# Performance work log

Hardware: AMD Instinct MI355X
Metric: run time of the kernel (lower is better)

The kernel has to match this reference:

```python
import math
import jax
import jax.numpy as jnp
from jax import lax
import numpy as np

D_MODEL = 1024
BATCH = 32
SEQ = 256
DEPTH = 4
DEC_BATCH = 8
DEC_SEQ = 2048
PAST_LEN = 512

GRID_W = 64
N_MIXERS = 3
LAYER_KIND = tuple(l % N_MIXERS for l in range(DEPTH))
LAYER_SLOT = tuple(LAYER_KIND[:l].count(LAYER_KIND[l]) for l in range(DEPTH))
N_DIFF = LAYER_KIND.count(0)
N_RET = LAYER_KIND.count(1)
N_HGRN = LAYER_KIND.count(2)

DA_HEADS = 8
DA_HEAD_DIM = 64
DA_V_DIM = 2 * DA_HEAD_DIM
DA_WIDTH = DA_HEADS * DA_V_DIM
DA_QK = 2 * DA_HEADS * DA_HEAD_DIM
DA_IN = 2 * DA_QK + 2 * DA_WIDTH
ROPE_BASE = 10000.0
Q_BLOCK = 128

RET_HEADS = 8
RET_DK = 128
RET_DV = 256
RET_WIDTH = RET_HEADS * RET_DV
RET_QK = RET_HEADS * RET_DK
RET_IN = 2 * RET_QK + 2 * RET_WIDTH

HG_HEADS = 8
HG_DK = 128
HG_DV = D_MODEL // HG_HEADS
HG_F = HG_HEADS * HG_DK
HG_WIDTH = HG_HEADS * HG_DV
HG_IN = 3 * HG_F + 2 * HG_WIDTH

CHUNK = 64
EPS = 1e-6


def rms_norm(x, gain=None):
    xf = x.astype(jnp.float32)
    y = xf * lax.rsqrt(jnp.mean(xf * xf, axis=-1, keepdims=True) + EPS)
    if gain is not None:
        y = y * gain.astype(jnp.float32)
    return y.astype(x.dtype)


def modulation(cvec, w, b):
    m = jax.nn.silu(cvec) @ w + b
    shift, scale, gate = jnp.split(m, 3, axis=-1)
    return shift[:, None, :], scale[:, None, :], gate[:, None, :]


def axial_rope(x):
    B, T, S, hd = x.shape
    rows = T // GRID_W
    row = jnp.repeat(jnp.arange(rows), GRID_W)
    col = jnp.broadcast_to(jnp.arange(GRID_W), (rows, GRID_W)).reshape(-1)
    n_pair = hd // 4
    inv = ROPE_BASE ** (-jnp.arange(n_pair, dtype=jnp.float32) / n_pair)
    ang = jnp.concatenate([row[:, None] * inv, col[:, None] * inv], axis=-1)
    cos = jnp.cos(ang)[None, :, None, :]
    sin = jnp.sin(ang)[None, :, None, :]
    xf = x.astype(jnp.float32).reshape(B, T, S, hd // 2, 2)
    x1, x2 = xf[..., 0], xf[..., 1]
    out = jnp.stack([x1 * cos - x2 * sin, x1 * sin + x2 * cos], axis=-1)
    return out.reshape(B, T, S, hd).astype(x.dtype)


def to_chunks(x):
    B, T = x.shape[:2]
    return jnp.moveaxis(x.reshape(B, T // CHUNK, CHUNK, *x.shape[2:]), 1, 0)


def from_chunks(x):
    n, B, C = x.shape[:3]
    return jnp.moveaxis(x, 0, 1).reshape(B, n * C, *x.shape[3:])


def diff_softmax_attend(q, k, v, lam):
    B, Tq, S, dh = q.shape
    H = S // 2
    nb = Tq // Q_BLOCK
    qb = jnp.moveaxis(q.reshape(B, nb, Q_BLOCK, S, dh), 1, 0)

    def block(qblk):
        s = jnp.einsum('bqsd,bksd->bsqk', qblk, k).astype(jnp.float32)
        p = jax.nn.softmax(s, axis=-1).reshape(B, H, 2, Q_BLOCK, -1)
        a = p[:, :, 0] - lam * p[:, :, 1]
        return jnp.einsum('bhqk,bkhe->bqhe', a.astype(v.dtype), v)

    o = lax.map(block, qb)
    return jnp.moveaxis(o, 0, 1).reshape(B, Tq, H, v.shape[-1])


def diff_attention(xn, w_in, w_out, lam_vec, sub_g, layer_idx, ctx_k=None, ctx_v=None):
    B, T, _ = xn.shape
    h = xn @ w_in
    q, k, v, g = jnp.split(h, [DA_QK, 2 * DA_QK, 2 * DA_QK + DA_WIDTH], axis=-1)
    q = q.reshape(B, T, 2 * DA_HEADS, DA_HEAD_DIM)
    k = k.reshape(B, T, 2 * DA_HEADS, DA_HEAD_DIM)
    v = v.reshape(B, T, DA_HEADS, DA_V_DIM)
    lam_init = 0.8 - 0.6 * math.exp(-0.3 * layer_idx)
    lf = lam_vec.astype(jnp.float32)
    lam = jnp.exp(jnp.sum(lf[0] * lf[1])) - jnp.exp(jnp.sum(lf[2] * lf[3])) + lam_init
    if ctx_k is None:
        keys, vals = k, v
    else:
        q = axial_rope(q)
        k = axial_rope(k)
        keys = jnp.concatenate([k, ctx_k.astype(k.dtype)], axis=1)
        vals = jnp.concatenate([v, ctx_v.astype(v.dtype)], axis=1)
    o = diff_softmax_attend(q * (DA_HEAD_DIM ** -0.5), keys, vals, lam)
    o = rms_norm(o, sub_g) * (1.0 - lam_init)
    y = (o.reshape(B, T, DA_WIDTH) * jax.nn.silu(g)) @ w_out
    return y, k, v


def retention_scan(q, k, v, log_g, s0):
    idx = jnp.arange(CHUNK, dtype=jnp.float32)
    diff = idx[:, None] - idx[None, :]
    causal = diff >= 0
    decay_mat = jnp.where(causal, jnp.exp(jnp.where(causal, diff, 0.0) * log_g[:, None, None]), 0.0)
    q_dec = jnp.exp((idx + 1.0)[:, None] * log_g[None, :])
    k_dec = jnp.exp((CHUNK - 1.0 - idx)[:, None] * log_g[None, :])
    chunk_dec = jnp.exp(CHUNK * log_g)[None, :, None, None]

    def step(S, inp):
        qc, kc, vc = inp
        sc = jnp.einsum('bthd,bshd->bhts', qc, kc) * decay_mat
        o = (jnp.einsum('bhts,bshe->bthe', sc, vc)
             + jnp.einsum('bthd,bhde->bthe', qc * q_dec[None, :, :, None], S))
        S = chunk_dec * S + jnp.einsum('bshd,bshe->bhde', kc * k_dec[None, :, :, None], vc)
        return S, o

    f32 = jnp.float32
    S, o = lax.scan(step, s0.astype(f32),
                    (to_chunks(q.astype(f32)), to_chunks(k.astype(f32)), to_chunks(v.astype(f32))))
    return from_chunks(o), S


def gla_scan(q, k, v, log_f, s0):
    idx = jnp.arange(CHUNK)
    causal = idx[:, None] >= idx[None, :]
    mid = CHUNK // 2

    def step(S, inp):
        qc, kc, vc, gc = inp
        b = lax.cumsum(gc, axis=1)
        ref = b[:, mid:mid + 1]
        sc = jnp.einsum('bthd,bshd->bhts', qc * jnp.exp(b - ref), kc * jnp.exp(ref - b))
        sc = jnp.where(causal, sc, 0.0)
        o = (jnp.einsum('bhts,bshe->bthe', sc, vc)
             + jnp.einsum('bthd,bhde->bthe', qc * jnp.exp(b), S))
        b_last = b[:, -1:]
        S = (jnp.exp(b_last[:, 0])[..., None] * S
             + jnp.einsum('bshd,bshe->bhde', kc * jnp.exp(b_last - b), vc))
        return S, o

    f32 = jnp.float32
    S, o = lax.scan(step, s0.astype(f32),
                    (to_chunks(q.astype(f32)), to_chunks(k.astype(f32)),
                     to_chunks(v.astype(f32)), to_chunks(log_f.astype(f32))))
    return from_chunks(o), S


def retention(xn, w_in, w_out, decay_param, s0=None):
    B, T, _ = xn.shape
    h = xn @ w_in
    q, k, v, g = jnp.split(h, [RET_QK, 2 * RET_QK, 2 * RET_QK + RET_WIDTH], axis=-1)
    q = q.reshape(B, T, RET_HEADS, RET_DK)
    k = k.reshape(B, T, RET_HEADS, RET_DK) * (RET_DK ** -0.5)
    v = v.reshape(B, T, RET_HEADS, RET_DV)
    log_g = jnp.log1p(-jnp.exp(decay_param.astype(jnp.float32)))
    if s0 is None:
        s0 = jnp.zeros((B, 2, RET_HEADS, RET_DK, RET_DV), jnp.float32)
    of, sf = retention_scan(q, k, v, log_g[0], s0[:, 0])
    ob, sb = retention_scan(q[:, ::-1], k[:, ::-1], v[:, ::-1], log_g[1], s0[:, 1])
    o = rms_norm(of + ob[:, ::-1]).astype(xn.dtype)
    y = (o.reshape(B, T, RET_WIDTH) * jax.nn.silu(g)) @ w_out
    return y, jnp.stack([sf, sb], axis=1)


def hgrn2(xn, w_in, w_out, lb_logits, norm_g, layer_idx, s0=None):
    B, T, _ = xn.shape
    h = xn @ w_in
    q, ff, fb, i, g = jnp.split(h, [HG_F, 2 * HG_F, 3 * HG_F, 3 * HG_F + HG_WIDTH], axis=-1)
    sm = jax.nn.softmax(lb_logits.astype(jnp.float32), axis=1)
    lb = lax.cumsum(sm, axis=1)[:, layer_idx] - sm[:, 0]

    def gates(fl, lbd):
        f = lbd + (1.0 - lbd) * jax.nn.sigmoid(fl.astype(jnp.float32))
        shp = (B, T, HG_HEADS, HG_DK)
        return jnp.log(f).reshape(shp), (1.0 - f).reshape(shp)

    q = jax.nn.silu(q).reshape(B, T, HG_HEADS, HG_DK)
    i = i.reshape(B, T, HG_HEADS, HG_DV)
    gf, kf = gates(ff, lb[0])
    gb, kb = gates(fb, lb[1])
    if s0 is None:
        s0 = jnp.zeros((B, 2, HG_HEADS, HG_DK, HG_DV), jnp.float32)
    of, sf = gla_scan(q, kf, i, gf, s0[:, 0])
    ob, sb = gla_scan(q[:, ::-1], kb[:, ::-1], i[:, ::-1], gb[:, ::-1], s0[:, 1])
    o = rms_norm(of + ob[:, ::-1], norm_g).astype(xn.dtype)
    y = (o.reshape(B, T, HG_WIDTH) * jax.nn.silu(g)) @ w_out
    return y, jnp.stack([sf, sb], axis=1)


def setup_inputs(seed: int = 0) -> dict:
    key = jax.random.key(seed)
    ks = jax.random.split(key, 24)
    f32 = jnp.float32
    D = D_MODEL

    def nrm(k, shape, s):
        return jax.random.normal(k, shape, f32) * s

    ret_base = jnp.asarray(np.log(2.0 ** (-5.0 - np.arange(RET_HEADS))), dtype=f32)
    return {
        'x_prompt': nrm(ks[0], (BATCH, SEQ, D), 1.0),
        'x_sample': nrm(ks[1], (DEC_BATCH, DEC_SEQ, D), 1.0),
        'cache_k': nrm(ks[2], (DEC_BATCH, N_DIFF, PAST_LEN, 2 * DA_HEADS, DA_HEAD_DIM), 1.0),
        'cache_v': nrm(ks[3], (DEC_BATCH, N_DIFF, PAST_LEN, DA_HEADS, DA_V_DIM), 1.0),
        'state_ret': nrm(ks[4], (DEC_BATCH, N_RET, 2, RET_HEADS, RET_DK, RET_DV), 0.5),
        'state_hgrn': nrm(ks[5], (DEC_BATCH, N_HGRN, 2, HG_HEADS, HG_DK, HG_DV), 0.5),
        'c': nrm(ks[6], (DEC_BATCH, D), 1.0),
        'c_ctx': nrm(ks[7], (D,), 1.0),
        'w_mod': nrm(ks[8], (DEPTH, D, 3 * D), 0.5 * D ** -0.5),
        'b_mod': nrm(ks[9], (DEPTH, 3 * D), 0.02),
        'g_pre': 1.0 + nrm(ks[10], (DEPTH, D), 0.05),
        'g_post': 1.0 + nrm(ks[11], (DEPTH, D), 0.05),
        'da_w_in': nrm(ks[12], (N_DIFF, D, DA_IN), D ** -0.5),
        'da_w_out': nrm(ks[13], (N_DIFF, DA_WIDTH, D), DA_WIDTH ** -0.5),
        'da_lambda': nrm(ks[14], (N_DIFF, 4, DA_HEAD_DIM), 0.1),
        'da_subln': 1.0 + nrm(ks[15], (N_DIFF, DA_V_DIM), 0.05),
        'ret_w_in': nrm(ks[16], (N_RET, D, RET_IN), D ** -0.5),
        'ret_w_out': nrm(ks[17], (N_RET, RET_WIDTH, D), RET_WIDTH ** -0.5),
        'ret_decay': ret_base + nrm(ks[18], (N_RET, 2, RET_HEADS), 0.05),
        'hg_w_in': nrm(ks[19], (N_HGRN, D, HG_IN), D ** -0.5),
        'hg_w_out': nrm(ks[20], (N_HGRN, HG_WIDTH, D), HG_WIDTH ** -0.5),
        'hg_lb': nrm(ks[21], (2, DEPTH, HG_F), 0.1),
        'hg_norm': 1.0 + nrm(ks[22], (N_HGRN, HG_DV), 0.05),
    }


def reference(x_prompt, x_sample, cache_k, cache_v, state_ret, state_hgrn, c, c_ctx,
              w_mod, b_mod, g_pre, g_post,
              da_w_in, da_w_out, da_lambda, da_subln,
              ret_w_in, ret_w_out, ret_decay,
              hg_w_in, hg_w_out, hg_lb, hg_norm):
    xp, xs = x_prompt, x_sample
    new_k, new_v, new_r, new_h = [], [], [], []
    for l in range(DEPTH):
        kind = LAYER_KIND[l]
        j = LAYER_SLOT[l]
        sh_p, sc_p, ga_p = modulation(c_ctx[None, :], w_mod[l], b_mod[l])
        sh_s, sc_s, ga_s = modulation(c, w_mod[l], b_mod[l])
        hp = rms_norm(xp, g_pre[l]) * (1.0 + sc_p) + sh_p
        hs = rms_norm(xs, g_pre[l]) * (1.0 + sc_s) + sh_s
        if kind == 0:
            yp, kp, vp = diff_attention(hp, da_w_in[j], da_w_out[j], da_lambda[j], da_subln[j], l)
            ys, _, _ = diff_attention(hs, da_w_in[j], da_w_out[j], da_lambda[j], da_subln[j], l,
                                      cache_k[:, j], cache_v[:, j])
            new_k.append(kp)
            new_v.append(vp)
        elif kind == 1:
# ... rest of the reference not shown
```

## Files before the change

kernel.hip:

```cpp
#include <hip/hip_runtime.h>
#include <hip/hip_cooperative_groups.h>
#include <cstdint>
#include <cstdio>
namespace cg = cooperative_groups;

#ifndef ONE_LAUNCH
#define ONE_LAUNCH 1
#endif

typedef unsigned short bf16_t;
typedef short bf16x8 __attribute__((ext_vector_type(8)));
typedef float f32x4 __attribute__((ext_vector_type(4)));

#define NTHR 512
#define HTID ((int)(threadIdx.x & 255))
#define HALFID ((int)(threadIdx.x >> 8))
#define VBID ((int)(blockIdx.x * 2 + (threadIdx.x >> 8)))
#define VGDIM ((int)(gridDim.x * 2))
#define HALF_LDS 74816
#define MIB ((size_t)1 << 20)
#define NPH 23
#define LDS_BYTES (2 * HALF_LDS)
#define LDS_SLOT 74752
#define MISC_CTR (MISC_ROPE + 524288)
// ... 304 lines not shown
        const uint2 pk = make_uint2(pack2(v[0], v[1]), pack2(v[2], v[3]));
        if (smp) {
          *(uint2*)(R0 + 64 * MIB / 2 + ((size_t)b * 2560 + t) * 1024 + c) = pk;
        } else {
          *(f32x4*)(p.out + OUT_CK + ((size_t)((b * 2 + slot) * 256 + t)) * 1024 + c) = v;
          *(uint2*)(R0 + 48 * MIB / 2 + (size_t)m * 1024 + c) = pk;
        }
      }
    } else {
      *(uint2*)(R0 + 160 * MIB / 2 + (size_t)m * 1024 + (n - 3072)) = make_uint2(pack2(silu_f(v[0]), silu_f(v[1])), pack2(silu_f(v[2]), silu_f(v[3])));
    }
  } else if (mode == GM_IN_RET_QKV) {
    if (n < 1024) *(uint2*)(R0 + (size_t)m * 1024 + n) = make_uint2(pack2(v[0], v[1]), pack2(v[2], v[3]));
    else if (n < 2048) { const float s = 0.08838834764831845f; *(uint2*)(R0 + PLANE_E + (size_t)m * 1024 + (n - 1024)) = make_uint2(pack2(v[0] * s, v[1] * s), pack2(v[2] * s, v[3] * s)); }
    else *(uint2*)(R0 + 2 * PLANE_E + (size_t)m * 2048 + (n - 2048)) = make_uint2(pack2(v[0], v[1]), pack2(v[2], v[3]));
  } else if (mode == GM_IN_RET_G) {
    *(uint2*)(R0 + (size_t)m * 2048 + n) = make_uint2(pack2(silu_f(v[0]), silu_f(v[1])), pack2(silu_f(v[2]), silu_f(v[3])));
  } else {
    if (n < 1024 || n >= 4096) v = (f32x4){silu_f(v[0]), silu_f(v[1]), silu_f(v[2]), silu_f(v[3])};
    *(uint2*)(R0 + (size_t)(n >> 10) * PLANE_E + (size_t)m * 1024 + (n & 1023)) = make_uint2(pack2(v[0], v[1]), pack2(v[2], v[3]));
  }
}

__device__ __forceinline__ void epi_da_v(const Params& p, int slot, int m, int n, f32x4 v) {
  bf16_t* R0 = (bf16_t*)p.ws;
  const int c = n - 2048, hh = c >> 7, e = c & 127;
  const uint2 pk = make_uint2(pack2(v[0], v[1]), pack2(v[2], v[3]));
  if (m >= 8192) {
    const int ms = m - 8192, b = ms >> 11, t = ms & 2047;
    *(uint2*)(R0 + 120 * MIB / 2 + ((size_t)((b * 8 + hh) * 128 + e)) * 2560 + t) = pk;
  } else {
    const int b = m >> 8, t = m & 255;
    float* o = p.out + OUT_CV + ((size_t)((b * 2 + slot) * 256 + t)) * 1024 + c;
    o[0] = v[0]; o[1024] = v[1]; o[2048] = v[2]; o[3072] = v[3];
    *(uint2*)(R0 + 104 * MIB / 2 + ((size_t)((b * 8 + hh) * 128 + e)) * 256 + t) = pk;
  }
}

__device__ __forceinline__ void gemm_phase(const Params& p, int l, int mode, unsigned char* lds, int phid) {
  const LayerInfo L = layer_info(p, l);
  bf16_t* R0 = (bf16_t*)p.ws;
  const bf16_t *Ap, *As, *Bt;
  int K, N;
  if (mode == GM_OUT) {
    K = L.WIDTH; N = 1024; Bt = (const bf16_t*)(p.ws + OFF_WOUT);
    const bf16_t* base = R0 + (L.kind == 0 ? 160 * MIB / 2 : (L.kind == 1 ? 4 * PLANE_E : 5 * PLANE_E));
    Ap = base; As = base + (size_t)8192 * K;
  } else {
    K = 1024; Ap = (const bf16_t*)(p.ws + OFF_HP); As = hs_ptr(p, l);
    Bt = (const bf16_t*)(p.ws + OFF_WIN) + (mode == GM_IN_RET_G ? (size_t)4096 * 1024 : 0);
    N = (mode == GM_IN_DA || mode == GM_IN_RET_QKV) ? 4096 : (mode == GM_IN_RET_G ? 2048 : 5120);
  }
  const int ntn = N >> 8, ntiles = 96 * ntn;
  const int extra = (mode == GM_IN_DA) ? 3072 : 0;
  const int tid = threadIdx.x, lane = tid & 63, wid = tid >> 6, wm = wid >> 2, wn = wid & 3, lr = lane & 15, lg = lane >> 4;
  const int G = gridDim.x;
  const bool swz = (G & 7) == 0;
  const int xcd = blockIdx.x & 7, snn = ntn >> 2, nst = 12 * snn;
  const int q0 = swz ? (int)(blockIdx.x >> 3) : (int)blockIdx.x, qstep = swz ? (G >> 3) : G;
  const int qlen = swz ? 32 * ((nst - xcd + 7) >> 3) : ntiles;
#define GEMM_TILE_OF(qq, m0_, n0_)                                                   \
  {                                                                                    \
    int it_ = (qq);                                                                    \
    if (swz) {                                                                         \
      const int st_ = xcd + 8 * ((qq) >> 5), tin_ = (qq) & 31;                         \
      const int smt_ = st_ / snn, snt_ = st_ - smt_ * snn;                             \
      it_ = (smt_ * 8 + (tin_ >> 2)) * ntn + snt_ * 4 + (tin_ & 3);                    \
    }                                                                                  \
    const int mt_ = it_ / ntn;                                                         \
    m0_ = mt_ * 256; n0_ = (it_ - mt_ * ntn) * 256;                                    \
  }
  bool pre = false;
  for (int q = q0; q < qlen; q += qstep) {
    int m0, n0;
    GEMM_TILE_OF(q, m0, n0)
    const bf16_t* A = m0 < 8192 ? Ap + (size_t)m0 * K : As + (size_t)(m0 - 8192) * K;
    const bf16_t* B = Bt + (size_t)n0 * K;
    const bool hasn = q + qstep < qlen;
    const bf16_t *An = A, *Bn = B;
    if (hasn) {
      int m1, n1;
      GEMM_TILE_OF(q + qstep, m1, n1)
      An = m1 < 8192 ? Ap + (size_t)m1 * K : As + (size_t)(m1 - 8192) * K;
      Bn = Bt + (size_t)n1 * K;
    }
    {
      f32x4 acc[8][4];
      if (mode == GM_IN_DA && n0 >= 2048 && n0 < 3072) {
        gemm_tile_compute<false>(A, B, K, lds, acc, pre, An, Bn, hasn);
#pragma unroll
        for (int mi = 0; mi < 8; ++mi)
#pragma unroll
          for (int ni = 0; ni < 4; ++ni)
            epi_da_v(p, L.slot, m0 + wm * 128 + mi * 16 + 4 * lg, n0 + wn * 64 + ni * 16 + lr, acc[mi][ni]);
      } else {
        gemm_tile_compute<true>(A, B, K, lds, acc, pre, An, Bn, hasn);
#pragma unroll
        for (int mi = 0; mi < 8; ++mi)
#pragma unroll
          for (int ni = 0; ni < 4; ++ni)
            epi_swapped(p, mode, L.slot, L.kind, m0 + wm * 128 + mi * 16 + lr, n0 + wn * 64 + ni * 16 + 4 * lg, acc[mi][ni]);
      }
    }
    pre = hasn;
  }
#undef GEMM_TILE_OF
  if (extra) { asm volatile("s_waitcnt vmcnt(0)" ::: "memory"); __syncthreads(); }
  for (int ci = VBID; ci < extra; ci += VGDIM) {
    {
      if (ci < 2048) {
        const int idx = (ci * 256 + HTID) * 8;
        const int b = idx >> 19, rem = idx & 524287, tp = rem >> 10, c = rem & 1023;
        const float* src = p.in[2] + ((size_t)((b * 2 + L.slot) * 512 + tp)) * 1024 + c;
        const float4 u0 = *(const float4*)src, u1 = *(const float4*)(src + 4);
        *(uint4*)(R0 + 64 * MIB / 2 + ((size_t)b * 2560 + 2048 + tp) * 1024 + c) = make_uint4(pack2(u0.x, u0.y), pack2(u0.z, u0.w), pack2(u1.x, u1.y), pack2(u1.z, u1.w));
      } else {
        const int i2 = ci - 2048;
        const int b = i2 >> 7, hh = (i2 >> 4) & 7, tt = (i2 >> 1) & 7, et = i2 & 1;
        convT_tile(p.in[3] + ((size_t)((b * 2 + L.slot) * 512 + tt * 64)) * 1024 + hh * 128 + et * 64, 1024,
                   R0 + 120 * MIB / 2 + ((size_t)((b * 8 + hh) * 128 + et * 64)) * 2560 + 2048 + tt * 64, 2560, lds + HALFID * HALF_LDS);
      }
    }
  }
}

__device__ __forceinline__ void attn_phase(const Params& p, int l, unsigned char* lds, const bool dry, int phid) {
  const int slot = l == 3 ? 1 : 0;
  const float lam_init = 0.8f - 0.6f * expf(-0.3f * (float)l);
  const int tid = threadIdx.x, lane = tid & 63, w = tid >> 6, lr = lane & 15, lg = lane >> 4;
  float lam;
  {
    const float* lf = p.in[14] + slot * 256;
    const float a = wave_sum(lf[lane] * lf[64 + lane]);
    const float b2 = wave_sum(lf[128 + lane] * lf[192 + lane]);
    lam = expf(a) - expf(b2) + lam_init;
  }
  bf16_t* R0 = (bf16_t*)p.ws;
  const float* subg = p.in[15] + slot * 128;
  for (int item = blockIdx.x; item < 1536; item += gridDim.x) {
    int grp, b, h, qt;
    if (item < 1024) { grp = 1; b = item >> 7; h = (item >> 4) & 7; qt = item & 15; }
    else { const int i2 = item - 1024; grp = 0; b = i2 >> 4; h = (i2 >> 1) & 7; qt = i2 & 1; }
    const int nkeys = grp ? 2560 : 256, ntile = nkeys >> 6;
    const int mq = (grp ? 8192 + b * 2048 : b * 256) + qt * 128 + w * 16 + lr;
    const bf16_t* Kg = grp ? R0 + 64 * MIB / 2 + (size_t)b * 2560 * 1024 + h * 128 : R0 + 48 * MIB / 2 + (size_t)b * 256 * 1024 + h * 128;
    const bf16_t* Vg = grp ? R0 + 120 * MIB / 2 + (size_t)(b * 8 + h) * 128 * 2560 : R0 + 104 * MIB / 2 + (size_t)(b * 8 + h) * 128 * 256;
    bf16x8 qf[2][2];
#pragma unroll
    for (int sub = 0; sub < 2; ++sub)
#pragma unroll
      for (int ks = 0; ks < 2; ++ks) qf[sub][ks] = *(const bf16x8*)(R0 + (size_t)mq * 1024 + h * 128 + sub * 64 + ks * 32 + lg * 8);
    LAS unsigned char* l3 = (LAS unsigned char*)lds;
    const int wu = __builtin_amdgcn_readfirstlane(w);
    int koff[2], voff[2];
#pragma unroll
    for (int j = 0; j < 2; ++j) {
      const int kr = (wu * 2 + j) * 4 + (lane >> 4);
      koff[j] = kr * 1024 + (((lane & 15) ^ (kr & 15)) << 3);
      const int er = (wu * 2 + j) * 8 + (lane >> 3);
      voff[j] = er * nkeys + (((lane & 7) ^ ((er >> 1) & 7)) << 3);
    }
#define ATT_STAGE_K(s, key0)                                                                                  \
  {                                                                                                           \
    _Pragma("unroll") for (int j = 0; j < 2; ++j)                                                             \
      __builtin_amdgcn_global_load_lds((const unsigned*)(Kg + (size_t)(key0) * 1024 + koff[j]), (LAS unsigned*)(l3 + (s) * 32768 + (wu * 2 + j) * 1024), 16, 0, 0); \
  }
#define ATT_STAGE_V(s, key0)                                                                                  \
  {                                                                                                           \
    _Pragma("unroll") for (int j = 0; j < 2; ++j)                                                             \
      __builtin_amdgcn_global_load_lds((const unsigned*)(Vg + (key0) + voff[j]), (LAS unsigned*)(l3 + (s) * 32768 + 16384 + (wu * 2 + j) * 1024), 16, 0, 0); \
  }
    const int xl = lg ^ lr;
    const int vsw = (lr >> 1) & 7;
    const int vlo = lr * 128 + ((((lg >> 1)) ^ vsw) << 4) + (lg & 1) * 8;
    float mx[2] = {-1e30f, -1e30f}, ls[2] = {0.f, 0.f};
    f32x4 o0[8], o1[8];
#pragma unroll
    for (int et = 0; et < 8; ++et) { o0[et] = (f32x4){0.f, 0.f, 0.f, 0.f}; o1[et] = (f32x4){0.f, 0.f, 0.f, 0.f}; }
    ATT_STAGE_K(0, 0);
    ATT_STAGE_V(0, 0);
    asm volatile("s_waitcnt vmcnt(0)" ::: "memory");
    __syncthreads();
    for (int kt = 0; kt < ntile; ++kt) {
      if (kt + 1 < ntile) { ATT_STAGE_K((kt + 1) & 1, (kt + 1) * 64); ATT_STAGE_V((kt + 1) & 1, (kt + 1) * 64); }
      const unsigned char* ks_ = lds + (kt & 1) * 32768 + lr * 256;
      const unsigned char* vs_ = lds + (kt & 1) * 32768 + 16384;
#pragma unroll
      for (int k2 = 0; k2 < 2; ++k2) {
        bf16x8 kfr[8];
        uint2 vlo_[8], vhi_[8];
#pragma unroll
        for (int sub = 0; sub < 2; ++sub)
#pragma unroll
          for (int nn = 0; nn < 2; ++nn)
#pragma unroll
            for (int ks = 0; ks < 2; ++ks)
              kfr[sub * 4 + nn * 2 + ks] = *(const bf16x8*)(ks_ + (2 * k2 + nn) * 4096 + ((xl ^ (sub * 8 + ks * 4)) << 4));
#pragma unroll
        for (int et = 0; et < 8; ++et) {
          vlo_[et] = *(const uint2*)(vs_ + et * 2048 + (vlo ^ (k2 << 6)));
          vhi_[et] = *(const uint2*)(vs_ + et * 2048 + (vlo ^ (k2 << 6) ^ 32));
        }
        SB;
        f32x4 s[2][2];
#pragma unroll
        for (int sub = 0; sub < 2; ++sub)
#pragma unroll
          for (int nn = 0; nn < 2; ++nn) {
            s[sub][nn] = MFMA(kfr[sub * 4 + nn * 2], qf[sub][0], ((f32x4){0.f, 0.f, 0.f, 0.f}));
            s[sub][nn] = MFMA(kfr[sub * 4 + nn * 2 + 1], qf[sub][1], s[sub][nn]);
          }
        SB;
        bf16x8 pf[2];
        float tmx[2];
#pragma unroll
        for (int sub = 0; sub < 2; ++sub) {
          float tm = fmaxf(fmaxf(fmaxf(s[sub][0][0], s[sub][0][1]), fmaxf(s[sub][0][2], s[sub][0][3])), fmaxf(fmaxf(s[sub][1][0], s[sub][1][1]), fmaxf(s[sub][1][2], s[sub][1][3])));
          tm = fmaxf(tm, __shfl_xor(tm, 16));
          tm = fmaxf(tm, __shfl_xor(tm, 32));
          tmx[sub] = tm;
        }
        if (__any((tmx[0] > mx[0] + 8.f) || (tmx[1] > mx[1] + 8.f))) {
#pragma unroll
          for (int sub = 0; sub < 2; ++sub) {
            const float mn = (tmx[sub] > mx[sub] + 8.f) ? tmx[sub] : mx[sub];
            const float sc = __builtin_amdgcn_exp2f(mx[sub] - mn);
            mx[sub] = mn;
            ls[sub] *= sc;
#pragma unroll
            for (int et = 0; et < 8; ++et) {
              if (sub == 0) { o0[et][0] *= sc; o0[et][1] *= sc; o0[et][2] *= sc; o0[et][3] *= sc; }
              else { o1[et][0] *= sc; o1[et][1] *= sc; o1[et][2] *= sc; o1[et][3] *= sc; }
            }
          }
        }
#pragma unroll
        for (int sub = 0; sub < 2; ++sub) {
          unsigned pw[4];
          float acc = 0.f;
#pragma unroll
          for (int nn = 0; nn < 2; ++nn) {
            float a[4];
#pragma unroll
            for (int r = 0; r < 4; ++r) { a[r] = __builtin_amdgcn_exp2f(s[sub][nn][r] - mx[sub]); acc += a[r]; }
            pw[nn * 2] = pack2(a[0], a[1]);
            pw[nn * 2 + 1] = pack2(a[2], a[3]);
          }
          ls[sub] += acc;
          union { unsigned u[4]; bf16x8 v; } cp;
          cp.u[0] = pw[0]; cp.u[1] = pw[1]; cp.u[2] = pw[2]; cp.u[3] = pw[3];
          pf[sub] = cp.v;
        }
        SB;
#pragma unroll
        for (int et = 0; et < 8; ++et) {
          union { unsigned u[4]; bf16x8 v; } cv;
          cv.u[0] = vlo_[et].x; cv.u[1] = vlo_[et].y; cv.u[2] = vhi_[et].x; cv.u[3] = vhi_[et].y;
          o0[et] = MFMA(cv.v, pf[0], o0[et]);
          o1[et] = MFMA(cv.v, pf[1], o1[et]);
        }
        SB;
      }
      asm volatile("s_waitcnt vmcnt(0)" ::: "memory");
      __syncthreads();
    }
    f32x4 o[8];
    {
      float t0 = ls[0], t1 = ls[1];
      t0 += __shfl_xor(t0, 16); t0 += __shfl_xor(t0, 32);
      t1 += __shfl_xor(t1, 16); t1 += __shfl_xor(t1, 32);
      const float c1 = 1.f / t0, c2 = lam / t1;
#pragma unroll
      for (int et = 0; et < 8; ++et)
#pragma unroll
        for (int r = 0; r < 4; ++r) o[et][r] = o0[et][r] * c1 - o1[et][r] * c2;
    }
#undef ATT_STAGE_K
#undef ATT_STAGE_V
    float ss = 0.f;
#pragma unroll
    for (int et = 0; et < 8; ++et)
#pragma unroll
      for (int r = 0; r < 4; ++r) ss += o[et][r] * o[et][r];
    ss += __shfl_xor(ss, 16);
    ss += __shfl_xor(ss, 32);
    const float rs = rsqrtf(ss * (1.f / 128.f) + 1e-6f) * (1.f - lam_init);
    bf16_t* gp = R0 + 160 * MIB / 2 + (size_t)mq * 1024 + h * 128;
#pragma unroll
    for (int et = 0; et < 8; ++et) {
      const int e0 = 16 * et + 4 * lg;
      const uint2 g = *(const uint2*)(gp + e0);
      const float4 sg = *(const float4*)(subg + e0);
      const float v0 = o[et][0] * rs * sg.x * lo_f(g.x), v1 = o[et][1] * rs * sg.y * hi_f(g.x);
      const float v2 = o[et][2] * rs * sg.z * lo_f(g.y), v3 = o[et][3] * rs * sg.w * hi_f(g.y);
      if (!dry) *(uint2*)(gp + e0) = make_uint2(pack2(v0, v1), pack2(v2, v3));
    }
  }
}

__device__ __forceinline__ bf16_t* hg_ob_row(const Params& p, int m) {
  const int c = m >> 9;
  float* base = c < 32 ? p.out + OUT_CK + (size_t)(c * 2 + 1) * 262144 : p.out + OUT_CV + (size_t)((c - 32) * 2 + 1) * 262144;
  return (bf16_t*)base + (size_t)(m & 511) * 1024;
}

template <int KIND, int DIR>
__device__ __forceinline__ void scan_item(const Params& p, int item, unsigned char* lds, const bool dry) {
  constexpr int DV = KIND == 1 ? 256 : 128, NSL = DV / 64, LDV = KIND == 1 ? 2048 : 1024;
  const int tid = HTID, lane = tid & 63, w = tid >> 6, lr = lane & 15, lg = lane >> 4;
  int grp, b, h, sl;
  {
    int it = item;
    if (it < 64 * NSL) grp = 1; else { grp = 0; it -= 64 * NSL; }
    sl = it % NSL; h = (it / NSL) & 7; b = it / (NSL * 8);
  }
  const int T = grp ? 2048 : 256, nch = T >> 6;
  const size_t mbase = grp ? (size_t)8192 + (size_t)b * 2048 : (size_t)b * 256;
  bf16_t* R0 = (bf16_t*)p.ws;
  const bf16_t* Qg = R0 + mbase * 1024 + h * 128;
  const bf16_t* Kg = R0 + (KIND == 1 ? PLANE_E : (DIR ? 2 * PLANE_E : PLANE_E)) + mbase * 1024 + h * 128;
  const bf16_t* Vg = R0 + (KIND == 1 ? 2 * PLANE_E : 3 * PLANE_E) + mbase * LDV + h * DV + sl * 64;
  bf16_t* Og = R0 + (KIND == 1 ? 4 * PLANE_E : 5 * PLANE_E) + mbase * LDV + h * DV + sl * 64;
  unsigned char* Qs = lds;
  unsigned char* X = lds + 17408;
  unsigned char* Vt = lds + 35840;
  unsigned char* StS = lds + 45056;
  unsigned char* Pm = lds + 62464;
  float* xch = (float*)(lds + 71680);
  float* blA = xch + 512;
  float* erA = xch + 640;
  const int dp = tid & 63, tq = tid >> 6, r0 = tq * 16, d0 = dp * 2;
  float cst0, cst1;
  if (KIND == 1) { cst0 = cst1 = log1pf(-expf(p.in[18][DIR * 8 + h])); }
  else {
    const float* lbp = p.in[21] + DIR * 4096 + h * 128 + d0;
    {
      const float x0 = lbp[0], x1 = lbp[1024], x2 = lbp[2048], x3 = lbp[3072];
      const float m = fmaxf(fmaxf(x0, x1), fmaxf(x2, x3));
      const float e0 = expf(x0 - m), e1 = expf(x1 - m), e2 = expf(x2 - m), e3 = expf(x3 - m);
      cst0 = (e1 + e2) / (e0 + e1 + e2 + e3);
    }
    {
      const float x0 = lbp[1], x1 = lbp[1025], x2 = lbp[2049], x3 = lbp[3073];
      const float m = fmaxf(fmaxf(x0, x1), fmaxf(x2, x3));
      const float e0 = expf(x0 - m), e1 = expf(x1 - m), e2 = expf(x2 - m), e3 = expf(x3 - m);
      cst1 = (e1 + e2) / (e0 + e1 + e2 + e3);
    }
  }
  f32x4 S[8];
  if (grp) {
    const float* s0 = (KIND == 1 ? p.in[4] : p.in[5]) + ((size_t)((b * 2 + DIR) * 8 + h) * 128) * DV + sl * 64 + 16 * w + lr + (size_t)(4 * lg) * DV;
    asm volatile("" : "+v"(s0));
#pragma unroll
    for (int dt = 0; dt < 8; ++dt)
#pragma unroll
      for (int r = 0; r < 4; ++r) S[dt][r] = s0[(16 * dt + r) * DV];
  } else {
#pragma unroll
    for (int dt = 0; dt < 8; ++dt) S[dt] = (f32x4){0.f, 0.f, 0.f, 0.f};
  }
  unsigned qv[16], kv[16], vv[8];
  const int ve2 = tid & 31, vq = tid >> 5;
  const int qoff = r0 * 512 + dp;
  const int voff = (8 * vq) * (LDV / 2) + ve2;
  const unsigned* Qg32 = (const unsigned*)Qg;
  const unsigned* Kg32 = (const unsigned*)Kg;
  const unsigned* Vg32 = (const unsigned*)Vg;
#define SCAN_ISSUE(c)                                                                                   \
  {                                                                                                     \
    const unsigned* q_ = Qg32 + (size_t)(c) * (64 * 512) + qoff;                                        \
    const unsigned* k_ = Kg32 + (size_t)(c) * (64 * 512) + qoff;                                        \
    const unsigned* v_ = Vg32 + (size_t)(c) * (64 * (LDV / 2)) + voff;                                  \
    asm volatile("" : "+v"(q_), "+v"(k_), "+v"(v_));                                                    \
    _Pragma("unroll") for (int i = 0; i < 16; ++i) { qv[i] = q_[i * 512]; kv[i] = k_[i * 512]; }        \
    _Pragma("unroll") for (int i = 0; i < 8; ++i) vv[i] = v_[i * (LDV / 2)];                            \
  }
  SCAN_ISSUE(DIR ? nch - 1 : 0);
  for (int ci = 0; ci < nch; ++ci) {
    const int c = DIR ? nch - 1 - ci : ci;
    float tot0 = 0.f, tot1 = 0.f;
    if (KIND == 1) { tot0 = tot1 = 16.f * cst0; }
    else {
#pragma unroll
      for (int i = 0; i < 16; ++i) {
        const float s0_ = 1.f / (1.f + __expf(-lo_f(kv[i]))), s1_ = 1.f / (1.f + __expf(-hi_f(kv[i])));
        tot0 += __logf(cst0 + (1.f - cst0) * s0_);
        tot1 += __logf(cst1 + (1.f - cst1) * s1_);
      }
    }
    *(float2*)(xch + tq * 128 + d0) = make_float2(tot0, tot1);
    __syncthreads();
    const float2 t0 = *(const float2*)(xch + d0), t1 = *(const float2*)(xch + 128 + d0), t2 = *(const float2*)(xch + 256 + d0), t3 = *(const float2*)(xch + 384 + d0);
    const float blast0 = (t0.x + t1.x) + (t2.x + t3.x), blast1 = (t0.y + t1.y) + (t2.y + t3.y);
    float ref0, ref1, run0, run1;
    if (DIR == 0) {
      ref0 = t0.x + t1.x; ref1 = t0.y + t1.y;
      run0 = (tq > 0 ? t0.x : 0.f) + (tq > 1 ? t1.x : 0.f) + (tq > 2 ? t2.x : 0.f);
      run1 = (tq > 0 ? t0.y : 0.f) + (tq > 1 ? t1.y : 0.f) + (tq > 2 ? t2.y : 0.f);
    } else {
      ref0 = t2.x + t3.x; ref1 = t2.y + t3.y;
      run0 = (tq < 3 ? t3.x : 0.f) + (tq < 2 ? t2.x : 0.f) + (tq < 1 ? t1.x : 0.f);
      run1 = (tq < 3 ? t3.y : 0.f) + (tq < 2 ? t2.y : 0.f) + (tq < 1 ? t1.y : 0.f);
    }
    unsigned ktp0[8], ktp1[8];
#pragma unroll
    for (int jj = 0; jj < 8; ++jj) {
      const int j = DIR ? 7 - jj : jj;
      float ka[2], kb[2];
#pragma unroll
      for (int hh = 0; hh < 2; ++hh) {
        const int i = 2 * j + (DIR ? 1 - hh : hh);
        float g0, g1, k0, k1;
        if (KIND == 1) { g0 = g1 = cst0; k0 = lo_f(kv[i]); k1 = hi_f(kv[i]); }
        else {
          const float s0_ = 1.f / (1.f + __expf(-lo_f(kv[i]))), s1_ = 1.f / (1.f + __expf(-hi_f(kv[i])));
          g0 = __logf(cst0 + (1.f - cst0) * s0_); g1 = __logf(cst1 + (1.f - cst1) * s1_);
          k0 = (1.f - cst0) * (1.f - s0_); k1 = (1.f - cst1) * (1.f - s1_);
        }
        run0 += g0; run1 += g1;
        *(unsigned*)(Qs + (r0 + i) * 272 + d0 * 2) = pack2(lo_f(qv[i]) * __expf(run0 - ref0), hi_f(qv[i]) * __expf(run1 - ref1));
        *(unsigned*)(X + (r0 + i) * 272 + d0 * 2) = pack2(k0 * __expf(ref0 - run0), k1 * __expf(ref1 - run1));
        ka[i & 1] = k0 * __expf(blast0 - run0);
        kb[i & 1] = k1 * __expf(blast1 - run1);
      }
      ktp0[j] = pack2(ka[0], ka[1]);
      ktp1[j] = pack2(kb[0], kb[1]);
    }
    if (tq == 0) { *(float2*)(blA + d0) = make_float2(__expf(blast0), __expf(blast1)); *(float2*)(erA + d0) = make_float2(__expf(ref0), __expf(ref1)); }
    {
      const unsigned a0 = (vv[0] & 0xffffu) | (vv[1] << 16), a1 = (vv[2] & 0xffffu) | (vv[3] << 16), a2 = (vv[4] & 0xffffu) | (vv[5] << 16), a3 = (vv[6] & 0xffffu) | (vv[7] << 16);
      const unsigned b0 = (vv[0] >> 16) | (vv[1] & 0xffff0000u), b1 = (vv[2] >> 16) | (vv[3] & 0xffff0000u), b2 = (vv[4] >> 16) | (vv[5] & 0xffff0000u), b3 = (vv[6] >> 16) | (vv[7] & 0xffff0000u);
      *(uint4*)(Vt + (2 * ve2) * 144 + vq * 16) = make_uint4(a0, a1, a2, a3);
      *(uint4*)(Vt + (2 * ve2 + 1) * 144 + vq * 16) = make_uint4(b0, b1, b2, b3);
    }
    if (ci + 1 < nch) { SCAN_ISSUE(DIR ? c - 1 : c + 1); }
    __syncthreads();
#pragma unroll
    for (int dt = 0; dt < 8; ++dt) {
      const float4 er4 = *(const float4*)(erA + 16 * dt + 4 * lg);
      *(uint2*)(StS + (16 * w + lr) * 272 + (16 * dt + 4 * lg) * 2) = make_uint2(pack2(S[dt][0] * er4.x, S[dt][1] * er4.y), pack2(S[dt][2] * er4.z, S[dt][3] * er4.w));
    }
    bf16x8 qf[4];
#pragma unroll
    for (int ks = 0; ks < 4; ++ks) qf[ks] = *(const bf16x8*)(Qs + (16 * w + lr) * 272 + ks * 64 + lg * 16);
    uint2 pv[4];
    {
      const int t = 16 * w + lr;
#pragma unroll
      for (int st = 0; st < 4; ++st) {
        f32x4 s = (f32x4){0.f, 0.f, 0.f, 0.f};
#pragma unroll
        for (int ks = 0; ks < 4; ++ks) {
          const bf16x8 kf = *(const bf16x8*)(X + (16 * st + lr) * 272 + ks * 64 + lg * 16);
          s = MFMA(kf, qf[ks], s);
        }
        float v[4];
#pragma unroll
        for (int r = 0; r < 4; ++r) {
          const int si = 16 * st + 4 * lg + r;
          const bool keep = DIR ? (t <= si) : (t >= si);
          v[r] = keep ? s[r] : 0.f;
        }
        pv[st] = make_uint2(pack2(v[0], v[1]), pack2(v[2], v[3]));
      }
    }
    __syncthreads();
#pragma unroll
    for (int st = 0; st < 4; ++st) *(uint2*)(Pm + (16 * w + lr) * 144 + (16 * st + 4 * lg) * 2) = pv[st];
    *(uint4*)(X + d0 * 144 + r0 * 2) = make_uint4(ktp0[0], ktp0[1], ktp0[2], ktp0[3]);
    *(uint4*)(X + d0 * 144 + r0 * 2 + 16) = make_uint4(ktp0[4], ktp0[5], ktp0[6], ktp0[7]);
    *(uint4*)(X + (d0 + 1) * 144 + r0 * 2) = make_uint4(ktp1[0], ktp1[1], ktp1[2], ktp1[3]);
    *(uint4*)(X + (d0 + 1) * 144 + r0 * 2 + 16) = make_uint4(ktp1[4], ktp1[5], ktp1[6], ktp1[7]);
    __syncthreads();
    {
      bf16x8 pf[2];
#pragma unroll
      for (int ks = 0; ks < 2; ++ks) pf[ks] = *(const bf16x8*)(Pm + (16 * w + lr) * 144 + ks * 64 + lg * 16);
      bf16_t* orow = (KIND == 2 && DIR) ? hg_ob_row(p, (int)mbase + c * 64 + 16 * w + lr) + h * DV + sl * 64 + 4 * lg
                                        : Og + (size_t)(c * 64 + 16 * w + lr) * LDV + 4 * lg;
#pragma unroll
      for (int et = 0; et < 4; ++et) {
        f32x4 o = (f32x4){0.f, 0.f, 0.f, 0.f};
#pragma unroll
        for (int ks = 0; ks < 2; ++ks) {
          const bf16x8 vf = *(const bf16x8*)(Vt + (16 * et + lr) * 144 + ks * 64 + lg * 16);
          o = MFMA(vf, pf[ks], o);
        }
#pragma unroll
        for (int ks = 0; ks < 4; ++ks) {
          const bf16x8 sf = *(const bf16x8*)(StS + (16 * et + lr) * 272 + ks * 64 + lg * 16);
          o = MFMA(sf, qf[ks], o);
        }
        bf16_t* op = orow + 16 * et;
        if (KIND == 1 && DIR) {
          const uint2 old = *(const uint2*)op;
          o[0] += lo_f(old.x); o[1] += hi_f(old.x); o[2] += lo_f(old.y); o[3] += hi_f(old.y);
        }
        if (!(KIND == 1 && DIR && dry)) *(uint2*)op = make_uint2(pack2(o[0], o[1]), pack2(o[2], o[3]));
      }
    }
    {
      bf16x8 vtf[2];
#pragma unroll
      for (int ks = 0; ks < 2; ++ks) vtf[ks] = *(const bf16x8*)(Vt + (16 * w + lr) * 144 + ks * 64 + lg * 16);
#pragma unroll
      for (int dt = 0; dt < 8; ++dt) {
        const float4 bl4 = *(const float4*)(blA + 16 * dt + 4 * lg);
        S[dt][0] *= bl4.x; S[dt][1] *= bl4.y; S[dt][2] *= bl4.z; S[dt][3] *= bl4.w;
#pragma unroll
        for (int ks = 0; ks < 2; ++ks) {
          const bf16x8 kf = *(const bf16x8*)(X + (16 * dt + lr) * 144 + ks * 64 + lg * 16);
          S[dt] = MFMA(kf, vtf[ks], S[dt]);
        }
      }
    }
    __syncthreads();
  }
#undef SCAN_ISSUE
  if (!grp) {
    float* so = p.out + (KIND == 1 ? OUT_SR : OUT_SH) + ((size_t)((b * 2 + DIR) * 8 + h) * 128) * DV + sl * 64 + 16 * w + lr + (size_t)(4 * lg) * DV;
    asm volatile("" : "+v"(so));
#pragma unroll
    for (int dt = 0; dt < 8; ++dt)
#pragma unroll
      for (int r = 0; r < 4; ++r) so[(16 * dt + r) * DV] = S[dt][r];
  }
}

template <int KIND, int DIR>
__device__ __forceinline__ void scan_phase(const Params& p, unsigned char* lds, const bool dry) {
  constexpr int NSL = (KIND == 1 ? 256 : 128) / 64;
  const int ns = 64 * NSL, npr = 256 * NSL;
  const int G = VGDIM, bid = VBID;
  int it, step, end = ns + npr;
  if (G > ns) {
    if (bid < ns) { it = bid; step = end; }
    else { it = ns + (bid - ns); step = G - ns; }
  } else { it = bid; step = G; }
  for (; it < end; it += step) scan_item<KIND, DIR>(p, it, lds, dry);
}

__device__ __forceinline__ void scan_phase_hg_both(const Params& p, unsigned char* lds, const bool dry) {
  const int G = VGDIM >> 1, bid = VBID;
  const int role = bid >= G;
  const int rb = role ? bid - G : bid;
  int it, step;
  if (G > 128) {
    if (rb < 128) { it = rb; step = 1 << 20; } else { it = rb; step = G - 128; }
  } else { it = rb; step = G; }
  if (role == 0) { for (; it < 640; it += step) scan_item<2, 0>(p, it, lds, dry); }
  else           { for (; it < 640; it += step) scan_item<2, 1>(p, it, lds, dry); }
}

template <int KIND>
__device__ __forceinline__ void normgate_phase(const Params& p, const bool dry) {
  constexpr int NCH = KIND == 1 ? 4 : 2, DV = KIND == 1 ? 256 : 128, LD = KIND == 1 ? 2048 : 1024;
  const int tid = HTID, lane = tid & 63, w = tid >> 6;
  const int hh = lane >> 3, sub = lane & 7;
  bf16_t* R0 = (bf16_t*)p.ws;
  bf16_t* Ob = R0 + (KIND == 1 ? 4 * PLANE_E : 5 * PLANE_E) + hh * DV + sub * 8;
  const bf16_t* Gb = R0 + (KIND == 1 ? 0 : 4 * PLANE_E) + hh * DV + sub * 8;
  float gn[NCH][8];
#pragma unroll
  for (int j = 0; j < NCH; ++j)
#pragma unroll
    for (int i = 0; i < 8; ++i) gn[j][i] = (KIND == 1) ? 1.f : p.in[22][j * 64 + sub * 8 + i];
  for (int row = VBID * 4 + w; row < 24576; row += VGDIM * 4) {
    bf16_t* op = Ob + (size_t)row * LD;
    const bf16_t* gp = Gb + (size_t)row * LD;
    uint4 ov[NCH], gv[NCH];
#pragma unroll
    for (int j = 0; j < NCH; ++j) { ov[j] = *(const uint4*)(op + j * 64); gv[j] = *(const uint4*)(gp + j * 64); }
    if (KIND == 2) {
      const bf16_t* bp = hg_ob_row(p, row) + hh * DV + sub * 8;
#pragma unroll
      for (int j = 0; j < NCH; ++j) {
        const uint4 bv = *(const uint4*)(bp + j * 64);
        ov[j].x = pack2(lo_f(ov[j].x) + lo_f(bv.x), hi_f(ov[j].x) + hi_f(bv.x));
        ov[j].y = pack2(lo_f(ov[j].y) + lo_f(bv.y), hi_f(ov[j].y) + hi_f(bv.y));
        ov[j].z = pack2(lo_f(ov[j].z) + lo_f(bv.z), hi_f(ov[j].z) + hi_f(bv.z));
        ov[j].w = pack2(lo_f(ov[j].w) + lo_f(bv.w), hi_f(ov[j].w) + hi_f(bv.w));
      }
    }
    float ss = 0.f;
#pragma unroll
    for (int j = 0; j < NCH; ++j) {
      const unsigned wv[4] = {ov[j].x, ov[j].y, ov[j].z, ov[j].w};
#pragma unroll
      for (int i = 0; i < 4; ++i) { const float a = lo_f(wv[i]), b2 = hi_f(wv[i]); ss += a * a + b2 * b2; }
    }
    ss += __shfl_xor(ss, 1);
    ss += __shfl_xor(ss, 2);
    ss += __shfl_xor(ss, 4);
    const float rs = rsqrtf(ss * (1.f / (float)DV) + 1e-6f);
#pragma unroll
    for (int j = 0; j < NCH; ++j) {
      const unsigned wv[4] = {ov[j].x, ov[j].y, ov[j].z, ov[j].w};
      const unsigned gw[4] = {gv[j].x, gv[j].y, gv[j].z, gv[j].w};
      unsigned r[4];
#pragma unroll
      for (int i = 0; i < 4; ++i)
        r[i] = pack2(lo_f(wv[i]) * rs * gn[j][2 * i] * lo_f(gw[i]), hi_f(wv[i]) * rs * gn[j][2 * i + 1] * hi_f(gw[i]));
      if (!dry) *(uint4*)(op + j * 64) = make_uint4(r[0], r[1], r[2], r[3]);
    }
  }
}

__device__ __forceinline__ void opaque_params(Params& q) {
  asm volatile("" : "+s"(q.out), "+s"(q.ws));
#pragma unroll
  for (int i = 0; i < 23; ++i) asm volatile("" : "+s"(q.in[i]));
}

struct BarState { unsigned* base; unsigned xcd, mycnt, nact, esub, etop; };
__device__ __forceinline__ void grid_barrier(BarState& b) {
  asm volatile("s_waitcnt vmcnt(0) lgkmcnt(0)" ::: "memory");
  __syncthreads();
  if (threadIdx.x == 0) {
    b.esub += b.mycnt; b.etop += b.nact;
    __builtin_amdgcn_fence(__ATOMIC_RELEASE, "agent");
    const unsigned old = __hip_atomic_fetch_add(b.base + 64 * b.xcd, 1u, __ATOMIC_RELAXED, __HIP_MEMORY_SCOPE_AGENT);
    if (old + 1u == b.esub) __hip_atomic_fetch_add(b.base + 512, 1u, __ATOMIC_RELAXED, __HIP_MEMORY_SCOPE_AGENT);
    while (__hip_atomic_load(b.base + 512, __ATOMIC_RELAXED, __HIP_MEMORY_SCOPE_AGENT) < b.etop) __builtin_amdgcn_s_sleep(1);
    __builtin_amdgcn_fence(__ATOMIC_ACQUIRE, "agent");
  }
  __syncthreads();
}
__device__ __forceinline__ void bar_census_post(BarState& b) {
  if (threadIdx.x == 0) __hip_atomic_fetch_add(b.base + 1024 + 64 * b.xcd, 1u, __ATOMIC_RELAXED, __HIP_MEMORY_SCOPE_AGENT);
}
__device__ __forceinline__ void bar_census_read(BarState& b) {
  if (threadIdx.x == 0) {
    unsigned n = 0;
    for (unsigned j = 0; j < 8; ++j) {
      const unsigned c = __hip_atomic_load(b.base + 1024 + 64 * j, __ATOMIC_RELAXED, __HIP_MEMORY_SCOPE_AGENT);
      n += (c != 0u);
      if (j == b.xcd) b.mycnt = c;
    }
    b.nact = n;
  }
}
#define GSYNC(n) { if ((n) == 0) { grid.sync(); bar_census_read(bst); } else grid_barrier(bst); }

#if defined(PH_ONLY)
#define PHASE(n, call) if (n == PH_ONLY) { const bool dry = false; call; }
#elif defined(REP_N)
#define PHASE(n, call) if (lo <= n && n < hi) { for (int rep = (n == REP_N ? 0 : 1); rep < 2; ++rep) { const bool dry = (rep == 0); call; if (!(fin && n + 1 == hi && rep == 1)) GSYNC(n) } }
#else
#define PHASE(n, call) if (lo <= n && n < hi) { const bool dry = false; call; if (!(fin && n + 1 == hi)) GSYNC(n) }
#endif

__device__ __forceinline__ void run_range(const Params& q, int lo, int hi, bool fin, cg::grid_group& grid, unsigned char* lds) {
  unsigned char* ldh = lds + HALFID * HALF_LDS;
  BarState bst; bst.base = (unsigned*)(q.ws + OFF_MISC + MISC_CTR); bst.xcd = xcc_id(); bst.mycnt = 0; bst.nact = 0; bst.esub = 0; bst.etop = 0;
  if (lo == 0) bar_census_post(bst);
  PHASE(0, phase0(q, ldh))
  PHASE(1, post_phase(q, -1, 0, ldh, dry))
  PHASE(2, gemm_phase(q, 0, GM_IN_DA, lds, 2))
  PHASE(3, attn_phase(q, 0, lds, dry, 3))
  PHASE(4, gemm_phase(q, 0, GM_OUT, lds, 4))
  PHASE(5, post_phase(q, 0, 1, ldh, dry))
  PHASE(6, gemm_phase(q, 1, GM_IN_RET_QKV, lds, 6))
  PHASE(7, (scan_phase<1, 0>(q, ldh, dry)))
  PHASE(8, (scan_phase<1, 1>(q, ldh, dry)))
  PHASE(9, gemm_phase(q, 1, GM_IN_RET_G, lds, 9))
  PHASE(10, normgate_phase<1>(q, dry))
  PHASE(11, gemm_phase(q, 1, GM_OUT, lds, 11))
  PHASE(12, post_phase(q, 1, 2, ldh, dry))
  PHASE(13, gemm_phase(q, 2, GM_IN_HG, lds, 13))
  PHASE(14, scan_phase_hg_both(q, ldh, dry))
  PHASE(16, normgate_phase<2>(q, dry))
  PHASE(17, gemm_phase(q, 2, GM_OUT, lds, 17))
  PHASE(18, post_phase(q, 2, 3, ldh, dry))
  PHASE(19, gemm_phase(q, 3, GM_IN_DA, lds, 19))
  PHASE(20, attn_phase(q, 3, lds, dry, 20))
  PHASE(21, gemm_phase(q, 3, GM_OUT, lds, 21))
  PHASE(22, post_phase(q, 3, 4, ldh, dry))
}

__global__ void __launch_bounds__(NTHR, 2) mega_fwd(Params p) {
  extern __shared__ __attribute__((aligned(16))) unsigned char lds[];
  cg::grid_group grid = cg::this_grid();
  run_range(p, p.ph_lo, p.ph_hi, true, grid, lds);
}

extern "C" void kernel_launch(void* const* d_in, const int* in_sizes, int n_in, void* d_out, int out_size, void* d_ws, size_t ws_size, hipStream_t stream) {
  static int grid_blocks = 0;
  if (grid_blocks == 0) {
    int dev = 0, cus = 0, per_cu = 0;
    hipGetDevice(&dev);
    hipDeviceGetAttribute(&cus, hipDeviceAttributeMultiprocessorCount, dev);
    hipFuncSetAttribute((const void*)mega_fwd, hipFuncAttributeMaxDynamicSharedMemorySize, LDS_BYTES);
    hipOccupancyMaxActiveBlocksPerMultiprocessor(&per_cu, (const void*)mega_fwd, NTHR, LDS_BYTES);
    if (per_cu < 1) per_cu = 1;
    if (per_cu > 1) per_cu = 1;
    if (cus < 1) cus = 256;
    grid_blocks = cus * per_cu;
    (void)hipGetLastError();
    if (n_in != 23 || ws_size < WS_NEED) { fprintf(stderr, "kernel_launch: unexpected n_in %d / ws_size %zu (need %zu)\n", n_in, ws_size, (size_t)WS_NEED); }
  }
  hipMemsetAsync((unsigned char*)d_ws + OFF_MISC + MISC_CTR, 0, 8192, stream);
  Params p{};
  for (int i = 0; i < 23; ++i) p.in[i] = (const float*)d_in[i];
  p.out = (float*)d_out;
  p.ws = (unsigned char*)d_ws;
#if ONE_LAUNCH
  p.ph_lo = 0; p.ph_hi = NPH;
  void* args[] = {&p};
  hipError_t e = hipLaunchCooperativeKernel((const void*)mega_fwd, dim3(grid_blocks), dim3(NTHR), args, LDS_BYTES, stream);
  if (e != hipSuccess) fprintf(stderr, "cooperative launch failed: %s (grid %d)\n", hipGetErrorString(e), grid_blocks);
#else
  for (int ph = 0; ph < NPH; ++ph) {
    p.ph_lo = ph; p.ph_hi = ph + 1;
    hipLaunchKernelGGL(mega_fwd, dim3(grid_blocks), dim3(NTHR), LDS_BYTES, stream, p);
  }
#endif
}
```

Before: 4.102 ms.

## Run retention forward and backward scans concurrently for sample tokens

The long sample-sequence retention scans now run in one phase, with half the virtual blocks doing the forward direction and half the backward. The backward pass writes into a separate scratch buffer (carved out of the output cache region) instead of accumulating onto the forward output, and the norm-gate phase sums the two. Prompt-token scans still run forward then backward, with a grid barrier between them. This is meant to halve the serial chunk chain on the critical path of the retention layer. In exchange it adds extra memory traffic for the separate buffer and the norm-gate sum, and uses the same barrier id twice.

```diff
diff --git a/kernel.hip b/kernel.hip
--- a/kernel.hip
+++ b/kernel.hip
@@ -630,6 +630,12 @@
   const int c = m >> 9;
   float* base = c < 32 ? p.out + OUT_CK + (size_t)(c * 2 + 1) * 262144 : p.out + OUT_CV + (size_t)((c - 32) * 2 + 1) * 262144;
   return (bf16_t*)base + (size_t)(m & 511) * 1024;
+}
+
+__device__ __forceinline__ bf16_t* ret_ob_row(const Params& p, int ms) {
+  const int c = ms >> 8;
+  float* base = c < 32 ? p.out + OUT_CK + (size_t)(c * 2 + 1) * 262144 : p.out + OUT_CV + (size_t)((c - 32) * 2 + 1) * 262144;
+  return (bf16_t*)base + (size_t)(ms & 255) * 2048;
 }
 
 template <int KIND, int DIR>
@@ -804,8 +810,10 @@
       bf16x8 pf[2];
 #pragma unroll
       for (int ks = 0; ks < 2; ++ks) pf[ks] = *(const bf16x8*)(Pm + (16 * w + lr) * 144 + ks * 64 + lg * 16);
+      const bool sep = DIR && (KIND == 2 || grp);
       bf16_t* orow = (KIND == 2 && DIR) ? hg_ob_row(p, (int)mbase + c * 64 + 16 * w + lr) + h * DV + sl * 64 + 4 * lg
-                                        : Og + (size_t)(c * 64 + 16 * w + lr) * LDV + 4 * lg;
+                   : (KIND == 1 && DIR && grp) ? ret_ob_row(p, b * 2048 + c * 64 + 16 * w + lr) + h * DV + sl * 64 + 4 * lg
+                                               : Og + (size_t)(c * 64 + 16 * w + lr) * LDV + 4 * lg;
 #pragma unroll
       for (int et = 0; et < 4; ++et) {
         f32x4 o = (f32x4){0.f, 0.f, 0.f, 0.f};
@@ -820,11 +828,11 @@
           o = MFMA(sf, qf[ks], o);
         }
         bf16_t* op = orow + 16 * et;
-        if (KIND == 1 && DIR) {
+        if (DIR && !sep) {
           const uint2 old = *(const uint2*)op;
           o[0] += lo_f(old.x); o[1] += hi_f(old.x); o[2] += lo_f(old.y); o[3] += hi_f(old.y);
         }
-        if (!(KIND == 1 && DIR && dry)) *(uint2*)op = make_uint2(pack2(o[0], o[1]), pack2(o[2], o[3]));
+        if (!(DIR && !sep && dry)) *(uint2*)op = make_uint2(pack2(o[0], o[1]), pack2(o[2], o[3]));
       }
     }
     {
@@ -868,6 +876,18 @@
   for (; it < end; it += step) scan_item<KIND, DIR>(p, it, lds, dry);
 }
 
+__device__ __forceinline__ void scan_phase_ret_sample(const Params& p, unsigned char* lds, const bool dry) {
+  const int G = VGDIM >> 1, bid = VBID;
+  const int role = bid >= G;
+  const int rb = role ? bid - G : bid;
+  if (role == 0) { for (int it = rb; it < 256; it += G) scan_item<1, 0>(p, it, lds, dry); }
+  else           { for (int it = rb; it < 256; it += G) scan_item<1, 1>(p, it, lds, dry); }
+}
+template <int DIR>
+__device__ __forceinline__ void scan_phase_ret_prompt(const Params& p, unsigned char* lds, const bool dry) {
+  for (int it = VBID; it < 1024; it += VGDIM) scan_item<1, DIR>(p, 256 + it, lds, dry);
+}
+
 __device__ __forceinline__ void scan_phase_hg_both(const Params& p, unsigned char* lds, const bool dry) {
   const int G = VGDIM >> 1, bid = VBID;
   const int role = bid >= G;
@@ -899,8 +919,8 @@
     uint4 ov[NCH], gv[NCH];
 #pragma unroll
     for (int j = 0; j < NCH; ++j) { ov[j] = *(const uint4*)(op + j * 64); gv[j] = *(const uint4*)(gp + j * 64); }
-    if (KIND == 2) {
-      const bf16_t* bp = hg_ob_row(p, row) + hh * DV + sub * 8;
+    if (KIND == 2 || row >= 8192) {
+      const bf16_t* bp = (KIND == 2 ? hg_ob_row(p, row) : ret_ob_row(p, row - 8192)) + hh * DV + sub * 8;
 #pragma unroll
       for (int j = 0; j < NCH; ++j) {
         const uint4 bv = *(const uint4*)(bp + j * 64);
@@ -989,8 +1009,9 @@
   PHASE(4, gemm_phase(q, 0, GM_OUT, lds, 4))
   PHASE(5, post_phase(q, 0, 1, ldh, dry))
   PHASE(6, gemm_phase(q, 1, GM_IN_RET_QKV, lds, 6))
-  PHASE(7, (scan_phase<1, 0>(q, ldh, dry)))
-  PHASE(8, (scan_phase<1, 1>(q, ldh, dry)))
+  PHASE(7, scan_phase_ret_sample(q, ldh, dry))
+  PHASE(8, scan_phase_ret_prompt<0>(q, ldh, dry))
+  PHASE(8, scan_phase_ret_prompt<1>(q, ldh, dry))
   PHASE(9, gemm_phase(q, 1, GM_IN_RET_G, lds, 9))
   PHASE(10, normgate_phase<1>(q, dry))
   PHASE(11, gemm_phase(q, 1, GM_OUT, lds, 11))
```

New measurement: 3.983 ms. 1.03x faster.
